# Performance work log

Measured on AMD Instinct MI355X. Metric: run time of the kernel, lower is better.

The kernel has to match this reference:

```python
"""Hybrid bidirectional encoder trunk: DEPTH layers of parallel head groups.

Each layer: RMSNorm -> one combined input projection whose columns are split among
three head groups (A: grouped-query attention with per-head RMS-normalised q/k and
2-D axial rotary over the token grid; B: multi-head latent attention with low-rank
compressed q/kv and a decoupled axial-rotary key shared across heads; C: differential
attention with learned lambda and symmetric ALiBi) -> concatenation over head groups
-> one output projection -> residual add; then RMSNorm -> gated MLP with a centred
depthwise width-3 convolution between up-projection and activation -> residual add.
A final RMSNorm closes the trunk.

Input  x: (BATCH, SEQ, D_MODEL) float32; per-layer weights stacked on a leading DEPTH axis.
Output   : (BATCH, SEQ, D_MODEL).
"""
import math
import jax, jax.numpy as jnp
from jax import lax
import numpy as np

D_MODEL = 1024
BATCH = 8
SEQ = 4096
DEPTH = 2

GRID_W = 64
Q_BLOCK = 128
HEAD_DIM = 64
N_HEADS_A = 8
N_KV_A = 2
N_HEADS_B = 4
MLA_Q_RANK = 192
MLA_KV_RANK = 128
MLA_NOPE = 64
MLA_ROPE = 32
MLA_V = 64
N_HEADS_C = 4
DIFF_QK = 32
DIFF_V = 64
D_FF = 2816
CONV_W = 3
ROPE_BASE = 10000.0
EPS = 1e-6
A_WIDTH = N_HEADS_A * HEAD_DIM + 2 * N_KV_A * HEAD_DIM
B_WIDTH = MLA_Q_RANK + MLA_KV_RANK + MLA_ROPE
C_WIDTH = 2 * N_HEADS_C * 2 * DIFF_QK + N_HEADS_C * DIFF_V
IN_WIDTH = A_WIDTH + B_WIDTH + C_WIDTH
MIX_WIDTH = N_HEADS_A * HEAD_DIM + N_HEADS_B * MLA_V + N_HEADS_C * DIFF_V


def rmsnorm(x, g):
    xf = x.astype(jnp.float32)
    y = xf * lax.rsqrt(jnp.mean(xf * xf, axis=-1, keepdims=True) + EPS)
    return (y * g.astype(jnp.float32)).astype(x.dtype)


def softmax_f32(logits, scale, dtype):
    return jax.nn.softmax(logits.astype(jnp.float32) * scale, axis=-1).astype(dtype)


def axial_rope_tables(rows, cols, dim):
    nf = dim // 4
    inv = ROPE_BASE ** (-jnp.arange(nf, dtype=jnp.float32) / nf)
    ar = rows.astype(jnp.float32)[:, None] * inv
    ac = cols.astype(jnp.float32)[:, None] * inv
    return (jnp.cos(ar), jnp.sin(ar), jnp.cos(ac), jnp.sin(ac))


def _rotate(v, c, s):
    h = v.shape[-1] // 2
    v1, v2 = v[..., :h], v[..., h:]
    return jnp.concatenate([v1 * c - v2 * s, v2 * c + v1 * s], axis=-1)


def apply_axial_rope(x, tabs):
    S = x.shape[1]
    shp = (S,) + (1,) * (x.ndim - 3) + (-1,)
    cr, sr, cc, sc = [t.reshape(shp) for t in tabs]
    xf = x.astype(jnp.float32)
    half = x.shape[-1] // 2
    out = jnp.concatenate([_rotate(xf[..., :half], cr, sr), _rotate(xf[..., half:], cc, sc)], axis=-1)
    return out.astype(x.dtype)


def to_blocks(x):
    B, S = x.shape[:2]
    return jnp.moveaxis(x.reshape((B, S // Q_BLOCK, Q_BLOCK) + x.shape[2:]), 1, 0)


def from_blocks(o):
    nb, B, blk = o.shape[:3]
    return jnp.moveaxis(o, 0, 1).reshape((B, nb * blk) + o.shape[3:])


def gqa_axial_mixer(qa, ka, va, q_gain, k_gain, tabs):
    B, S, _ = qa.shape
    G = N_HEADS_A // N_KV_A
    q = apply_axial_rope(rmsnorm(qa.reshape(B, S, N_HEADS_A, HEAD_DIM), q_gain), tabs)
    k = apply_axial_rope(rmsnorm(ka.reshape(B, S, N_KV_A, HEAD_DIM), k_gain), tabs)
    v = va.reshape(B, S, N_KV_A, HEAD_DIM)
    scale = HEAD_DIM ** -0.5

    def block(qb):
        qg = qb.reshape(qb.shape[0], Q_BLOCK, N_KV_A, G, HEAD_DIM)
        logits = jnp.einsum('bqkgd,bskd->bkgqs', qg, k)
        p = softmax_f32(logits, scale, v.dtype)
        o = jnp.einsum('bkgqs,bskd->bqkgd', p, v)
        return o.reshape(qb.shape[0], Q_BLOCK, N_HEADS_A * HEAD_DIM)

    return from_blocks(lax.map(block, to_blocks(q)))


def mla_mixer(cq, ckv, kr, q_gain, w_uq, kv_gain, w_ukv, tabs):
    B, S, _ = cq.shape
    q = (rmsnorm(cq, q_gain) @ w_uq).reshape(B, S, N_HEADS_B, MLA_NOPE + MLA_ROPE)
    qn = q[..., :MLA_NOPE]
    qr = apply_axial_rope(q[..., MLA_NOPE:], tabs)
    kv = (rmsnorm(ckv, kv_gain) @ w_ukv).reshape(B, S, N_HEADS_B, MLA_NOPE + MLA_V)
    kn, v = kv[..., :MLA_NOPE], kv[..., MLA_NOPE:]
    kr = apply_axial_rope(kr, tabs)
    scale = (MLA_NOPE + MLA_ROPE) ** -0.5

    def block(args):
        qnb, qrb = args
        logits = jnp.einsum('bqhd,bshd->bhqs', qnb, kn) + jnp.einsum('bqhr,bsr->bhqs', qrb, kr)
        p = softmax_f32(logits, scale, v.dtype)
        return jnp.einsum('bhqs,bshe->bqhe', p, v)

    o = from_blocks(lax.map(block, (to_blocks(qn), to_blocks(qr))))
    return o.reshape(B, S, N_HEADS_B * MLA_V)


def diff_alibi_mixer(qc, kc, vc, lq1, lk1, lq2, lk2, subln, lam_init, pos):
    B, S, _ = qc.shape
    q = qc.reshape(B, S, N_HEADS_C, 2, DIFF_QK)
    k = kc.reshape(B, S, N_HEADS_C, 2, DIFF_QK)
    v = vc.reshape(B, S, N_HEADS_C, DIFF_V)
    f32 = jnp.float32
    lam = (jnp.exp(jnp.sum(lq1.astype(f32) * lk1.astype(f32)))
           - jnp.exp(jnp.sum(lq2.astype(f32) * lk2.astype(f32))) + lam_init)
    slopes = 2.0 ** (-8.0 * jnp.arange(1, N_HEADS_C + 1, dtype=f32) / N_HEADS_C)
    scale = DIFF_QK ** -0.5

    def block(args):
        qb, qp = args
        logits = jnp.einsum('bqhid,bshid->bhiqs', qb, k).astype(f32) * scale
        bias = -slopes[:, None, None, None] * jnp.abs(qp[:, None] - pos[None, :])[None, None]
        p = jax.nn.softmax(logits + bias, axis=-1)
        a = (p[:, :, 0] - lam * p[:, :, 1]).astype(v.dtype)
        return jnp.einsum('bhqs,bshe->bqhe', a, v)

    o = from_blocks(lax.map(block, (to_blocks(q), pos.reshape(S // Q_BLOCK, Q_BLOCK))))
    o = rmsnorm(o, subln) * (1.0 - lam_init)
    return o.reshape(B, S, N_HEADS_C * DIFF_V)


def conv_gated_mlp(h, w_up, conv_w, conv_b, w_down):
    u = h @ w_up
    up = jnp.pad(u, ((0, 0), (1, 1), (0, 0)))
    u = up[:, :-2] * conv_w[0] + up[:, 1:-1] * conv_w[1] + up[:, 2:] * conv_w[2] + conv_b
    g, val = u[..., :D_FF], u[..., D_FF:]
    return (jax.nn.silu(g) * val) @ w_down


def setup_inputs(seed: int = 0) -> dict:
    key = jax.random.key(seed)
    ks = jax.random.split(key, 21)

    def nrm(k, shape, scale):
        return scale * jax.random.normal(k, shape, jnp.float32)

    def gain(k, shape):
        return 1.0 + 0.02 * jax.random.normal(k, shape, jnp.float32)

    L = DEPTH
    return dict(
        x=jax.random.normal(ks[0], (BATCH, SEQ, D_MODEL), jnp.float32),
        norm_attn=gain(ks[1], (L, D_MODEL)),
        w_in=nrm(ks[2], (L, D_MODEL, IN_WIDTH), D_MODEL ** -0.5),
        q_norm_a=gain(ks[3], (L, HEAD_DIM)),
        k_norm_a=gain(ks[4], (L, HEAD_DIM)),
        q_a_norm_b=gain(ks[5], (L, MLA_Q_RANK)),
        w_uq_b=nrm(ks[6], (L, MLA_Q_RANK, N_HEADS_B * (MLA_NOPE + MLA_ROPE)), MLA_Q_RANK ** -0.5),
        kv_a_norm_b=gain(ks[7], (L, MLA_KV_RANK)),
        w_ukv_b=nrm(ks[8], (L, MLA_KV_RANK, N_HEADS_B * (MLA_NOPE + MLA_V)), MLA_KV_RANK ** -0.5),
        lambda_q1_c=nrm(ks[9], (L, DIFF_QK), 0.1),
        lambda_k1_c=nrm(ks[10], (L, DIFF_QK), 0.1),
        lambda_q2_c=nrm(ks[11], (L, DIFF_QK), 0.1),
        lambda_k2_c=nrm(ks[12], (L, DIFF_QK), 0.1),
        subln_c=gain(ks[13], (L, DIFF_V)),
        w_out=nrm(ks[14], (L, MIX_WIDTH, D_MODEL), MIX_WIDTH ** -0.5),
        norm_ffn=gain(ks[15], (L, D_MODEL)),
        w_up=nrm(ks[16], (L, D_MODEL, 2 * D_FF), D_MODEL ** -0.5),
        conv_w=nrm(ks[17], (L, CONV_W, 2 * D_FF), CONV_W ** -0.5),
        conv_b=nrm(ks[18], (L, 2 * D_FF), 0.01),
        w_down=nrm(ks[19], (L, D_FF, D_MODEL), D_FF ** -0.5),
        final_norm=gain(ks[20], (D_MODEL,)),
    )


def reference(x, norm_attn, w_in, q_norm_a, k_norm_a, q_a_norm_b, w_uq_b, kv_a_norm_b, w_ukv_b,
              lambda_q1_c, lambda_k1_c, lambda_q2_c, lambda_k2_c, subln_c, w_out,
              norm_ffn, w_up, conv_w, conv_b, w_down, final_norm):
    B, S, _ = x.shape
    ROWS = S // GRID_W
    rows = jnp.repeat(jnp.arange(ROWS, dtype=jnp.int32), GRID_W)
    cols = jnp.tile(jnp.arange(GRID_W, dtype=jnp.int32), ROWS)
    tabs_a = axial_rope_tables(rows, cols, HEAD_DIM)
    tabs_b = axial_rope_tables(rows, cols, MLA_ROPE)
    pos = jnp.arange(S, dtype=jnp.float32)
    sizes = [N_HEADS_A * HEAD_DIM, N_KV_A * HEAD_DIM, N_KV_A * HEAD_DIM,
             MLA_Q_RANK, MLA_KV_RANK, MLA_ROPE,
             N_HEADS_C * 2 * DIFF_QK, N_HEADS_C * 2 * DIFF_QK, N_HEADS_C * DIFF_V]
    splits = [int(c) for c in np.cumsum(sizes)[:-1]]

    for l in range(DEPTH):
        lam_init = 0.8 - 0.6 * math.exp(-0.3 * l)
        h = rmsnorm(x, norm_attn[l])
        z = h @ w_in[l]
        qa, ka, va, cq, ckv, kr, qc, kc, vc = jnp.split(z, splits, axis=-1)
        o_a = gqa_axial_mixer(qa, ka, va, q_norm_a[l], k_norm_a[l], tabs_a)
        o_b = mla_mixer(cq, ckv, kr, q_a_norm_b[l], w_uq_b[l], kv_a_norm_b[l], w_ukv_b[l], tabs_b)
        o_c = diff_alibi_mixer(qc, kc, vc, lambda_q1_c[l], lambda_k1_c[l], lambda_q2_c[l],
                               lambda_k2_c[l], subln_c[l], lam_init, pos)
        x = x + jnp.concatenate([o_a, o_b, o_c], axis=-1) @ w_out[l]
        h = rmsnorm(x, norm_ffn[l])
        x = x + conv_gated_mlp(h, w_up[l], conv_w[l], conv_b[l], w_down[l])

    return rmsnorm(x, final_norm)
```

## Files before the change

kernel.hip:

```cpp
#include <hip/hip_runtime.h>
#include <hip/hip_cooperative_groups.h>
#include <stdint.h>
#include <math.h>
#include <stdio.h>
namespace cg = cooperative_groups;

typedef unsigned short bf16_t;
typedef short bf16x8 __attribute__((ext_vector_type(8)));
typedef short s16x4 __attribute__((ext_vector_type(4)));
typedef float f32x4 __attribute__((ext_vector_type(4)));
typedef float f32x16 __attribute__((ext_vector_type(16)));
typedef unsigned u32x4 __attribute__((ext_vector_type(4)));
typedef unsigned u32x2 __attribute__((ext_vector_type(2)));
typedef __bf16 bf2_t __attribute__((ext_vector_type(2)));
typedef float f32x2 __attribute__((ext_vector_type(2)));
#define DI __device__ __forceinline__

constexpr int M_TOK = 32768, SEQ = 4096, DM = 1024, INW = 1888, INWP = 2048, DFF = 2816, DFF2 = 5632;
constexpr float EPS = 1e-6f;
constexpr float LOG2E = 1.4426950408889634f;
constexpr int NTHR = 512, NWAVE = NTHR / 64;
constexpr int XLD = 1024 + 64, ALD = DFF + 64;

constexpr size_t SZ_WIN = (size_t)2 * INWP * XLD * 2, SZ_WUQ = (size_t)2 * 512 * 192 * 2, SZ_WUKV = (size_t)2 * 512 * 128 * 2,
                 SZ_WOUT = (size_t)2 * 1024 * XLD * 2, SZ_WUP = (size_t)2 * DFF2 * XLD * 2, SZ_WDN = (size_t)2 * 1024 * ALD * 2;
constexpr size_t OFF_WIN = 0, OFF_WUQ = OFF_WIN + SZ_WIN, OFF_WUKV = OFF_WUQ + SZ_WUQ, OFF_WOUT = OFF_WUKV + SZ_WUKV,
                 OFF_WUP = OFF_WOUT + SZ_WOUT, OFF_WDN = OFF_WUP + SZ_WUP, OFF_TAB = OFF_WDN + SZ_WDN, OFF_XB = OFF_TAB + 16384;
constexpr size_t OFF_SSX = OFF_XB + (size_t)M_TOK * XLD * 2, OFF_SSCQ = OFF_SSX + (size_t)M_TOK * 16 * 4, OFF_SSCKV = OFF_SSCQ + (size_t)M_TOK * 4 * 4,
                 OFF_BIG = OFF_SSCKV + (size_t)M_TOK * 2 * 4;
constexpr size_t OFF_QA = OFF_BIG, OFF_KA = OFF_QA + (size_t)M_TOK * 512 * 2,
                 OFF_VA = OFF_KA + (size_t)M_TOK * 128 * 2, OFF_CQ = OFF_VA + (size_t)M_TOK * 128 * 2, OFF_CKV = OFF_CQ + (size_t)M_TOK * 192 * 2,
                 OFF_QB = OFF_CKV + (size_t)M_TOK * 128 * 2, OFF_KB = OFF_QB + (size_t)M_TOK * 384 * 2, OFF_VB = OFF_KB + (size_t)M_TOK * 384 * 2,
                 OFF_QC = OFF_VB + (size_t)M_TOK * 256 * 2, OFF_KC = OFF_QC + (size_t)M_TOK * 256 * 2, OFF_VC = OFF_KC + (size_t)M_TOK * 256 * 2,
                 OFF_MIX = OFF_VC + (size_t)M_TOK * 256 * 2, OFF_END1 = OFF_MIX + (size_t)M_TOK * XLD * 2;
constexpr size_t OFF_ACT = OFF_BIG, OFF_END2 = OFF_ACT + (size_t)M_TOK * ALD * 2;
static_assert(OFF_END1 <= (size_t)512 * 1024 * 1024 && OFF_END2 <= (size_t)512 * 1024 * 1024, "workspace");

struct Params {
    const float *x, *norm_attn, *w_in, *qn_a, *kn_a, *qan_b, *w_uq, *kvn_b, *w_ukv, *lq1, *lk1, *lq2, *lk2, *subln, *w_out, *norm_ffn, *w_up,
        *conv_w, *conv_b, *w_down, *final_norm;
    float* out;
    unsigned char* ws;
};

DI unsigned pk2(float a, float b) { f32x2 v = {a, b}; bf2_t r = __builtin_convertvector(v, bf2_t); return __builtin_bit_cast(unsigned, r); }
DI void unpack8(u32x4 r, float* v) {
    v[0] = __uint_as_float(r.x << 16); v[1] = __uint_as_float(r.x & 0xffff0000u);
    v[2] = __uint_as_float(r.y << 16); v[3] = __uint_as_float(r.y & 0xffff0000u);
    v[4] = __uint_as_float(r.z << 16); v[5] = __uint_as_float(r.z & 0xffff0000u);
    v[6] = __uint_as_float(r.w << 16); v[7] = __uint_as_float(r.w & 0xffff0000u);
}
DI u32x4 pack8(const float* v) { u32x4 r; r.x = pk2(v[0], v[1]); r.y = pk2(v[2], v[3]); r.z = pk2(v[4], v[5]); r.w = pk2(v[6], v[7]); return r; }
DI int tid_opaque(int wv) { int t; asm volatile("v_mbcnt_lo_u32_b32 %0, -1, 0\n\tv_mbcnt_hi_u32_b32 %0, -1, %0" : "=v"(t)); return t | (wv << 6); }
DI int bid_opaque() { int b = blockIdx.x; asm volatile("" : "+s"(b)); return b; }
DI float shflx(float v, int mask, int lane) { return __int_as_float(__builtin_amdgcn_ds_bpermute((lane ^ mask) << 2, __float_as_int(v))); }
DI float wave_sum(float v, int lane) {
#pragma unroll
    for (int o = 32; o >= 1; o >>= 1) v += shflx(v, o, lane);
    return v;
}

template <bool UPPERM>
DI void prep_weight(const float* __restrict__ W, const float* __restrict__ gain, bf16_t* __restrict__ Wt, int ldw, int K, int N, int Npad, int gtid, int gthreads) {
    const int total = Npad * (K / 8);
    for (int idx = gtid; idx < total; idx += gthreads) {
        const int n = idx % Npad, kc = idx / Npad;
        int ns = n;
        if (UPPERM) { const int j = n >> 8, r = n & 255; ns = (r < 128) ? (128 * j + r) : (DFF + 128 * j + r - 128); }
        float v[8];
#pragma unroll
        for (int j = 0; j < 8; ++j) { const int k = kc * 8 + j; v[j] = (n < N) ? W[(size_t)k * N + ns] * (gain ? gain[k] : 1.0f) : 0.f; }
        *(u32x4*)(Wt + (size_t)n * ldw + kc * 8) = pack8(v);
    }
}

DI void convert_x(const float* X, bf16_t* XB, float* SSX, int wv) {
    const int tid_ = tid_opaque(wv);
    const int lane = tid_ & 63, gw = bid_opaque() * NWAVE + (tid_ >> 6), nw = gridDim.x * NWAVE;
    for (int row = gw; row < M_TOK; row += nw) {
        const f32x4* xr = (const f32x4*)(X + (size_t)row * 1024);
        float ss = 0.f;
#pragma unroll
        for (int i = 0; i < 4; ++i) {
            const f32x4 v = xr[lane + 64 * i];
            ss += v[0] * v[0] + v[1] * v[1] + v[2] * v[2] + v[3] * v[3];
            u32x2 w; w.x = pk2(v[0], v[1]); w.y = pk2(v[2], v[3]);
            *(u32x2*)(XB + (size_t)row * XLD + (lane + 64 * i) * 4) = w;
        }
        ss = wave_sum(ss, lane);
        if (lane < 16) SSX[(size_t)row * 16 + lane] = (lane == 0) ? ss : 0.f;
    }
}
DI void final_norm(const bf16_t* XB, float* Out, const float* __restrict__ g, const float* SSX, int wv) {
    const int tid_ = tid_opaque(wv);
    const int lane = tid_ & 63, gw = bid_opaque() * NWAVE + (tid_ >> 6), nw = gridDim.x * NWAVE;
    for (int row = gw; row < M_TOK; row += nw) {
        float ss = (lane < 16) ? SSX[(size_t)row * 16 + lane] : 0.f;
        ss = wave_sum(ss, lane);
        const float rstd = rsqrtf(ss * (1.0f / 1024.0f) + EPS);
        f32x4* orow = (f32x4*)(Out + (size_t)row * 1024);
#pragma unroll
        for (int i = 0; i < 4; ++i) {
            const u32x2 w = *(const u32x2*)(XB + (size_t)row * XLD + (lane + 64 * i) * 4);
            f32x4 r; r[0] = __uint_as_float(w.x << 16); r[1] = __uint_as_float(w.x & 0xffff0000u); r[2] = __uint_as_float(w.y << 16); r[3] = __uint_as_float(w.y & 0xffff0000u);
            const f32x4 gv = ((const f32x4*)g)[lane + 64 * i];
            orow[lane + 64 * i] = r * rstd * gv;
        }
    }
}
DI float row_rstd(const float* ssx, int m) {
    const f32x4* pp = (const f32x4*)(ssx + (size_t)m * 16);
    const f32x4 a = (pp[0] + pp[1]) + (pp[2] + pp[3]);
    return rsqrtf(((a[0] + a[1]) + (a[2] + a[3])) * (1.0f / 1024.0f) + EPS);
}

constexpr int GSTR = 128, GOP = 256 * GSTR;
constexpr int SMEM_BYTES = 4 * GOP;
constexpr int SMEM_CONV = 256 * 132 * 4;
constexpr int SMEM_TOTAL = SMEM_CONV > SMEM_BYTES ? SMEM_CONV : SMEM_BYTES;

DI void gemm_mainloop(const bf16_t* __restrict__ Ab, const unsigned (&aoff)[4], const bool (&av)[4], const bf16_t* __restrict__ Bb, unsigned boff, int ldb, int nk, unsigned char* smem, f32x4 (&acc)[8][4], int tid) {
    const int lane = tid & 63, wid = tid >> 6, wr = wid >> 2, wc = wid & 3;
    const int lrow = tid >> 3, lc = tid & 7;
    u32x4 ra[4], rb[4];
#pragma unroll
    for (int i = 0; i < 8; ++i)
#pragma unroll
        for (int j = 0; j < 4; ++j) acc[i][j] = (f32x4){0.f, 0.f, 0.f, 0.f};
    const u32x4 zero4 = {0u, 0u, 0u, 0u};
#define G_LOAD(KT) { _Pragma("unroll") for (int i = 0; i < 4; ++i) { const u32x4 t_ = *(const u32x4*)((const unsigned char*)Ab + (size_t)(aoff[i] + (unsigned)((KT) * 128))); ra[i] = av[i] ? t_ : zero4; rb[i] = *(const u32x4*)((const unsigned char*)Bb + (size_t)(boff + (unsigned)(i * 128 * ldb) + (unsigned)((KT) * 128))); } }
#define G_WRITE(BUF) { int so_ = (BUF) * 2 * GOP + wboff; asm volatile("" : "+v"(so_)); unsigned char* wb_ = smem + so_; _Pragma("unroll") for (int i = 0; i < 4; ++i) { *(u32x4*)(wb_ + i * 64 * GSTR) = ra[i]; *(u32x4*)(wb_ + GOP + i * 64 * GSTR) = rb[i]; } }
    const int wboff = lrow * GSTR + ((lc ^ (lrow & 7)) << 4);
    const int foff = (lane & 15) * GSTR;
    const int fsw[2] = {(((lane >> 4)) ^ (lane & 7)) << 4, (((lane >> 4) + 4) ^ (lane & 7)) << 4};
    G_LOAD(0);
    G_WRITE(0);
    __syncthreads();
    for (int kt = 0; kt < nk; ++kt) {
        { const int kl = (kt + 1 < nk) ? kt + 1 : nk - 1; G_LOAD(kl); }
        const unsigned char* sa = smem + (kt & 1) * 2 * GOP + wr * 128 * GSTR + foff;
        const unsigned char* sb = smem + (kt & 1) * 2 * GOP + GOP + wc * 64 * GSTR + foff;
        int so_ = ((kt + 1) & 1) * 2 * GOP + wboff; asm volatile("" : "+v"(so_));
        unsigned char* wb_ = smem + so_;
#pragma unroll
        for (int kk = 0; kk < 2; ++kk) {
            bf16x8 af[8], bfr[4];
#pragma unroll
            for (int i = 0; i < 4; ++i) bfr[i] = *(const bf16x8*)(sb + i * 16 * GSTR + fsw[kk]);
#pragma unroll
            for (int i = 0; i < 8; ++i) af[i] = *(const bf16x8*)(sa + i * 16 * GSTR + fsw[kk]);
#pragma unroll
            for (int mi = 0; mi < 8; ++mi) {
#pragma unroll
                for (int ni = 0; ni < 4; ++ni) acc[mi][ni] = __builtin_amdgcn_mfma_f32_16x16x32_bf16(bfr[ni], af[mi], acc[mi][ni], 0, 0, 0);
                if (kk == 1) { if (mi < 4) *(u32x4*)(wb_ + mi * 64 * GSTR) = ra[mi]; else *(u32x4*)(wb_ + GOP + (mi - 4) * 64 * GSTR) = rb[mi - 4]; }
            }
        }
        __builtin_amdgcn_sched_group_barrier(0x008, 32, 0);
#pragma unroll
        for (int g = 0; g < 8; ++g) { __builtin_amdgcn_sched_group_barrier(0x008, 4, 0); __builtin_amdgcn_sched_group_barrier(0x200, 1, 0); }
        __syncthreads();
    }
#undef G_LOAD
#undef G_WRITE
}

template <class Epi>
DI void gemm_tile(const bf16_t* __restrict__ A, int lda, const bf16_t* __restrict__ Bt, int ldb, int K, int m0, int n0, unsigned char* smem, const Epi& epi, int wv) {
    const int tid = tid_opaque(wv), lane = tid & 63, wid = tid >> 6, wr = wid >> 2, wc = wid & 3;
    const int lrow = tid >> 3, lc = tid & 7;
    unsigned aoff[4];
    const bool av[4] = {true, true, true, true};
#pragma unroll
    for (int i = 0; i < 4; ++i) aoff[i] = (unsigned)((lrow + 64 * i) * lda + lc * 8) * 2u;
    const unsigned boff = (unsigned)(lrow * ldb + lc * 8) * 2u;
    f32x4 acc[8][4];
    gemm_mainloop(A + (size_t)m0 * lda, aoff, av, Bt + (size_t)n0 * ldb, boff, ldb, K / 64, smem, acc, tid);
    epi(acc, m0 + wr * 128, n0 + wc * 64, lane);
}

template <class Epi>
DI void gemm_phase(const bf16_t* A, int lda, const bf16_t* Bt, int ldb, int K, int Mrows, int Ncols, unsigned char* smem, const Epi& epi, int wv) {
    const int nN = Ncols / 256, nM = Mrows / 256;
    const int bid = bid_opaque(), G = gridDim.x;
    const int xcd = bid & 7, lb = bid >> 3, nlb = G >> 3, mper = nM >> 3, nloc = mper * nN;
    for (int j = lb; j < nloc; j += nlb) {
        const int g = j / (4 * nN), rem = j - g * 4 * nN;
        const int mt = xcd * mper + g * 4 + (rem & 3), nt = rem >> 2;
        gemm_tile(A, lda, Bt, ldb, K, mt * 256, nt * 256, smem, epi, wv);
    }
}

DI float dot4(f32x4 a) { return (a[0] * a[0] + a[1] * a[1]) + (a[2] * a[2] + a[3] * a[3]); }
DI void st4bf(bf16_t* dst, f32x4 v) { u32x2 w; w.x = pk2(v[0], v[1]); w.y = pk2(v[2], v[3]); *(u32x2*)dst = w; }

template <bool XIN_F32>
struct EpiResid2 {
    const float* Xin; bf16_t* XB; float* SSX;
    DI void operator()(const f32x4 (&acc)[8][4], int mb, int nb, int lane) const {
        const int q = lane >> 4;
#pragma unroll
        for (int mi = 0; mi < 8; ++mi) {
            const int m = mb + mi * 16 + (lane & 15);
            float ss = 0.f;
#pragma unroll
            for (int ni = 0; ni < 4; ++ni) {
                const int col = nb + ni * 16 + q * 4;
                bf16_t* xb = XB + (size_t)m * XLD + col;
                f32x4 r;
                if (XIN_F32) r = *(const f32x4*)(Xin + (size_t)m * 1024 + col);
                else { const u32x2 w = *(const u32x2*)xb; r[0] = __uint_as_float(w.x << 16); r[1] = __uint_as_float(w.x & 0xffff0000u); r[2] = __uint_as_float(w.y << 16); r[3] = __uint_as_float(w.y & 0xffff0000u); }
                r += acc[mi][ni];
                st4bf(xb, r);
                ss += dot4(r);
            }
            ss += shflx(ss, 16, lane); ss += shflx(ss, 32, lane);
            if (q == 0) SSX[(size_t)m * 16 + (nb >> 6)] = ss;
        }
    }
};

struct EpiInProj {
    const float *ssx, *tab, *gq, *gk;
    bf16_t *QA, *KA, *VA, *CQ, *CKV, *KB, *QC, *KC, *VC;
    float *sscq, *ssckv;
    DI void operator()(const f32x4 (&acc)[8][4], int mb, int nb, int lane) const {
        const int q = lane >> 4, ml = lane & 15;
        const float qsA = 0.125f * LOG2E, qsC = 0.17677669529663687f * LOG2E;
        if (nb < 640) {
            const bool isq = nb < 512;
            const int head = isq ? (nb >> 6) : ((nb - 512) >> 6);
            const float* g = isq ? gq : gk;
            f32x4 gv[4];
#pragma unroll
            for (int ni = 0; ni < 4; ++ni) gv[ni] = *(const f32x4*)(g + ni * 16 + q * 4);
#pragma unroll
            for (int mi = 0; mi < 8; ++mi) {
                const int m = mb + mi * 16 + ml, b = m >> 12, s = m & 4095;
                const float rs = row_rstd(ssx, m);
                f32x4 v[4];
                float ss = 0.f;
#pragma unroll
                for (int ni = 0; ni < 4; ++ni) { v[ni] = acc[mi][ni] * rs; ss += dot4(v[ni]); }
                ss += shflx(ss, 16, lane); ss += shflx(ss, 32, lane);
                const float r2 = rsqrtf(ss * (1.0f / 64.0f) + EPS);
#pragma unroll
                for (int ni = 0; ni < 4; ++ni) v[ni] = v[ni] * r2 * gv[ni];
                const float* tr = tab + (s >> 6) * 16 + q * 4;
                const float* tq = tab + (s & 63) * 16 + q * 4;
                const f32x4 c0 = *(const f32x4*)tr, s0 = *(const f32x4*)(tr + 1024), c1 = *(const f32x4*)tq, s1 = *(const f32x4*)(tq + 1024);
                f32x4 o0 = v[0] * c0 - v[1] * s0, o1 = v[1] * c0 + v[0] * s0, o2 = v[2] * c1 - v[3] * s1, o3 = v[3] * c1 + v[2] * s1;
                bf16_t* dst;
                if (isq) { o0 *= qsA; o1 *= qsA; o2 *= qsA; o3 *= qsA; dst = QA + ((size_t)(b * 8 + head) * SEQ + s) * 64 + q * 4; }
                else dst = KA + ((size_t)(b * 2 + head) * SEQ + s) * 64 + q * 4;
                st4bf(dst, o0); st4bf(dst + 16, o1); st4bf(dst + 32, o2); st4bf(dst + 48, o3);
            }
        } else if (nb < 768) {
            const int head = (nb - 640) >> 6;
#pragma unroll
            for (int mi = 0; mi < 8; ++mi) {
                const int m = mb + mi * 16 + ml, b = m >> 12, s = m & 4095;
                const float rs = row_rstd(ssx, m);
                bf16_t* dst = VA + ((size_t)(b * 2 + head) * SEQ + s) * 64 + q * 4;
#pragma unroll
                for (int ni = 0; ni < 4; ++ni) st4bf(dst + ni * 16, acc[mi][ni] * rs);
            }
        } else {
            const bool sq = nb < 1088;
#pragma unroll
            for (int mi = 0; mi < 8; ++mi) {
                const int m = mb + mi * 16 + ml, b = m >> 12, s = m & 4095;
                const float rs = row_rstd(ssx, m);
                float ss = 0.f;
#pragma unroll
                for (int ni = 0; ni < 4; ++ni) {
                    const int n16 = nb + ni * 16;
                    f32x4 v = acc[mi][ni] * rs;
                    if (n16 < 960) { st4bf(CQ + (size_t)m * 192 + (n16 - 768) + q * 4, v); ss += dot4(v); }
                    else if (n16 < 1088) { st4bf(CKV + (size_t)m * 128 + (n16 - 960) + q * 4, v); ss += dot4(v); }
                    else if (n16 < 1120) {
                        f32x4 pr;
#pragma unroll
                        for (int i = 0; i < 4; ++i) pr[i] = shflx(v[i], 32, lane);
                        const int pos = (n16 >= 1104) ? (s & 63) : (s >> 6);
                        const float* tc = tab + 2048 + pos * 8 + (q & 1) * 4;
                        const f32x4 c = *(const f32x4*)tc, sn = *(const f32x4*)(tc + 512);
                        const f32x4 o = (q < 2) ? (v * c - pr * sn) : (v * c + pr * sn);
#pragma unroll
                        for (int hh = 0; hh < 4; ++hh) st4bf(KB + ((size_t)(b * 4 + hh) * SEQ + s) * 96 + 64 + (n16 - 1088) + q * 4, o);
                    } else if (n16 < 1376) { const int c = n16 - 1120 + q * 4; st4bf(QC + ((size_t)(b * 4 + (c >> 6)) * SEQ + s) * 64 + (c & 63), v * qsC); }
                    else if (n16 < 1632) { const int c = n16 - 1376 + q * 4; st4bf(KC + ((size_t)(b * 4 + (c >> 6)) * SEQ + s) * 64 + (c & 63), v); }
                    else if (n16 < 1888) { const int c = n16 - 1632 + q * 4; st4bf(VC + ((size_t)(b * 4 + (c >> 6)) * SEQ + s) * 64 + (c & 63), v); }
                }
                if (sq) {
                    ss += shflx(ss, 16, lane); ss += shflx(ss, 32, lane);
                    if (q == 0) { if (nb < 960) sscq[(size_t)m * 4 + ((nb - 768) >> 6)] = ss; else ssckv[(size_t)m * 2 + ((nb - 960) >> 6)] = ss; }
                }
            }
        }
    }
};
struct EpiMlaQ {
    bf16_t* QB; const float* tab; const float* sscq; float qscale;
    DI void operator()(const f32x4 (&acc)[8][4], int mb, int nb, int lane) const {
#pragma unroll
        for (int mi = 0; mi < 8; ++mi) {
            const int m = mb + mi * 16 + (lane & 15), q = lane >> 4, b = m >> 12, s = m & 4095;
            const f32x4 sp = *(const f32x4*)(sscq + (size_t)m * 4);
            const float rs = rsqrtf((sp[0] + sp[1] + sp[2]) * (1.0f / 192.0f) + EPS) * qscale;
#pragma unroll
            for (int ni = 0; ni < 4; ++ni) {
                const int nt = nb + ni * 16;
                if (nt >= 384) continue;
                const int head = nt / 96, dt = nt - head * 96;
                f32x4 v = acc[mi][ni] * rs;
                f32x4 pr;
#pragma unroll
                for (int i = 0; i < 4; ++i) pr[i] = shflx(v[i], 32, lane);
                if (dt >= 64) {
                    const int pos = (dt >= 80) ? (s & 63) : (s >> 6);
                    const float* tc = tab + 2048 + pos * 8 + (q & 1) * 4;
                    const f32x4 c = *(const f32x4*)tc, sn = *(const f32x4*)(tc + 512);
                    v = (q < 2) ? (v * c - pr * sn) : (v * c + pr * sn);
                }
                st4bf(QB + ((size_t)(b * 4 + head) * SEQ + s) * 96 + dt + q * 4, v);
            }
        }
    }
};
struct EpiMlaKV {
    bf16_t* KB; bf16_t* VB; const float* ssckv;
    DI void operator()(const f32x4 (&acc)[8][4], int mb, int nb, int lane) const {
#pragma unroll
        for (int mi = 0; mi < 8; ++mi) {
            const int m = mb + mi * 16 + (lane & 15), b = m >> 12, s = m & 4095;
            const f32x2 sp = *(const f32x2*)(ssckv + (size_t)m * 2);
            const float rs = rsqrtf((sp[0] + sp[1]) * (1.0f / 128.0f) + EPS);
#pragma unroll
            for (int ni = 0; ni < 4; ++ni) {
// ... 4 lines not shown
                else st4bf(VB + rowi * 64 + (d - 64), acc[mi][ni] * rs);
            }
        }
    }
};

DI void up_conv_tile(const bf16_t* __restrict__ XB, const bf16_t* __restrict__ Wt, const float* __restrict__ ssx, const float* __restrict__ cw, const float* __restrict__ cb,
                     bf16_t* __restrict__ ACT, int b, int jt, int nt, unsigned char* smem, int wv) {
    const int tid = tid_opaque(wv), lane = tid & 63, wid = tid >> 6, wr = wid >> 2, wc = wid & 3;
    const int lrow = tid >> 3, lc = tid & 7;
    const int tbase = jt * 254 - 1;
    unsigned aoff[4];
    bool av[4];
#pragma unroll
    for (int i = 0; i < 4; ++i) {
        const int tl = tbase + lrow + 64 * i;
        av[i] = (unsigned)tl < 4096u;
        const int tc = tl < 0 ? 0 : (tl > 4095 ? 4095 : tl);
        aoff[i] = (unsigned)(tc * XLD + lc * 8) * 2u;
    }
    const unsigned boff = (unsigned)(lrow * XLD + lc * 8) * 2u;
    f32x4 acc[8][4];
    gemm_mainloop(XB + (size_t)b * SEQ * XLD, aoff, av, Wt + (size_t)nt * 256 * XLD, boff, XLD, 16, smem, acc, tid);
    float* T = (float*)smem;
    const int q = lane >> 4, ml = lane & 15;
    float rs[8];
#pragma unroll
    for (int mi = 0; mi < 8; ++mi) {
        const int tl = tbase + wr * 128 + mi * 16 + ml;
        const int tc = tl < 0 ? 0 : (tl > 4095 ? 4095 : tl);
        rs[mi] = row_rstd(ssx, b * SEQ + tc);
    }
#pragma unroll
    for (int h = 0; h < 2; ++h) {
        if ((wc & 1) == h) {
#pragma unroll
            for (int mi = 0; mi < 8; ++mi)
#pragma unroll
                for (int ni = 0; ni < 4; ++ni) *(f32x4*)(T + (wr * 128 + mi * 16 + ml) * 132 + (wc >> 1) * 64 + ni * 16 + q * 4) = acc[mi][ni] * rs[mi];
        }
        __syncthreads();
        {
            const int cq = tid & 15, rg = tid >> 4, ch = nt * 128 + h * 64 + cq * 4;
            const f32x4 wg0 = *(const f32x4*)(cw + ch), wg1 = *(const f32x4*)(cw + DFF2 + ch), wg2 = *(const f32x4*)(cw + 2 * DFF2 + ch), bg = *(const f32x4*)(cb + ch);
            const f32x4 wv0 = *(const f32x4*)(cw + DFF + ch), wv1 = *(const f32x4*)(cw + DFF2 + DFF + ch), wv2 = *(const f32x4*)(cw + 2 * DFF2 + DFF + ch), bv = *(const f32x4*)(cb + DFF + ch);
            const int r0 = rg * 8, rm = r0 > 0 ? r0 - 1 : 0;
            f32x4 gm = *(const f32x4*)(T + rm * 132 + cq * 4), vm = *(const f32x4*)(T + rm * 132 + 64 + cq * 4);
            f32x4 g0 = *(const f32x4*)(T + r0 * 132 + cq * 4), v0 = *(const f32x4*)(T + r0 * 132 + 64 + cq * 4);
#pragma unroll
            for (int rr = 0; rr < 8; ++rr) {
                const int r = r0 + rr, rp = r < 255 ? r + 1 : 255;
                const f32x4 gp = *(const f32x4*)(T + rp * 132 + cq * 4), vp = *(const f32x4*)(T + rp * 132 + 64 + cq * 4);
                const f32x4 gg = wg0 * gm + wg1 * g0 + wg2 * gp + bg;
                const f32x4 vv = wv0 * vm + wv1 * v0 + wv2 * vp + bv;
                f32x4 o;
#pragma unroll
                for (int e = 0; e < 4; ++e) o[e] = gg[e] * __builtin_amdgcn_rcpf(1.0f + __builtin_amdgcn_exp2f(-LOG2E * gg[e])) * vv[e];
                const int tl = tbase + r;
                if (r >= 1 && r <= 254 && tl <= 4095) st4bf(ACT + ((size_t)b * SEQ + tl) * ALD + ch, o);
                gm = g0; g0 = gp; vm = v0; v0 = vp;
            }
        }
        __syncthreads();
    }
}
DI void up_conv_phase(const bf16_t* XB, const bf16_t* Wt, const float* ssx, const float* cw, const float* cb, bf16_t* ACT, unsigned char* smem, int wv) {
    constexpr int NT = DFF / 128, MT = 17;
    const int bid = bid_opaque(), G = gridDim.x;
    const int xcd = bid & 7, lb = bid >> 3, nlb = G >> 3, nloc = MT * NT, full = (MT / 4) * 4 * NT, gs = MT - (MT / 4) * 4;
    for (int j = lb; j < nloc; j += nlb) {
        int jt, nt;
        if (j < full) { const int g = j / (4 * NT), rem = j - g * 4 * NT; jt = g * 4 + (rem & 3); nt = rem >> 2; }
        else { const int j2 = j - full; jt = (MT / 4) * 4 + j2 % gs; nt = j2 / gs; }
        up_conv_tile(XB, Wt, ssx, cw, cb, ACT, xcd, jt, nt, smem, wv);
    }
}

constexpr int ATT_STAGE = 64 * 208 + 8192;

template <int DQK, bool DIFF>
DI void attn_tile(const unsigned char* cur, int kt, f32x16 (&O)[DIFF ? 2 : 1][2], float (&mrun)[DIFF ? 2 : 1], float (&lsum)[DIFF ? 2 : 1], const bf16x8 (&qf)[DIFF ? 2 : 1][DIFF ? 2 : DQK / 16],
               int kfo, int vfo0, int vfo1, float qpos, float slope2, int h) {
    constexpr int NQT = DIFF ? 2 : 1, KS = DIFF ? 2 : DQK / 16, KSTR = DQK * 2 + 16;
        bf16x8 kfr[2][KS], vfr[2][2][2];
#pragma unroll
        for (int kh = 0; kh < 2; ++kh)
#pragma unroll
            for (int ks = 0; ks < KS; ++ks) kfr[kh][ks] = *(const bf16x8*)(cur + kfo + kh * 32 * KSTR + (ks * 16) * 2);
        if (!DIFF) {
#pragma unroll
            for (int kh = 0; kh < 2; ++kh)
#pragma unroll
                for (int s2 = 0; s2 < 2; ++s2)
#pragma unroll
                    for (int d = 0; d < 2; ++d) {
                        const unsigned char* va = cur + (d ? vfo1 : vfo0) + (kh * 32 + 16 * s2) * 128;
                        const s16x4 lo = __builtin_amdgcn_ds_read_tr16_b64_v4i16((__attribute__((address_space(3))) s16x4*)(va));
                        const s16x4 hi = __builtin_amdgcn_ds_read_tr16_b64_v4i16((__attribute__((address_space(3))) s16x4*)(va + 8 * 128));
                        vfr[kh][s2][d] = __builtin_shufflevector(lo, hi, 0, 1, 2, 3, 4, 5, 6, 7);
                    }
        }
        __builtin_amdgcn_sched_barrier(0);
#pragma unroll
        for (int qt = 0; qt < NQT; ++qt) {
            bf16x8 pf[2][2];
            f32x16 S[2];
#pragma unroll
            for (int kh = 0; kh < 2; ++kh) {
#pragma unroll
                for (int i = 0; i < 16; ++i) S[kh][i] = 0.f;
#pragma unroll
                for (int ks = 0; ks < KS; ++ks) S[kh] = __builtin_amdgcn_mfma_f32_32x32x16_bf16(kfr[kh][ks], qf[qt][ks], S[kh], 0, 0, 0);
            }
            if (DIFF && qt == 0) {
#pragma unroll
                for (int kh = 0; kh < 2; ++kh)
#pragma unroll
                    for (int ks = 0; ks < KS; ++ks) kfr[kh][ks] = *(const bf16x8*)(cur + kfo + kh * 32 * KSTR + (32 + ks * 16) * 2);
            }
            if (DIFF) {
                const float d0 = qpos - (float)(kt * 64 + 4 * h);
#pragma unroll
                for (int kh = 0; kh < 2; ++kh)
#pragma unroll
                    for (int i = 0; i < 16; ++i) S[kh][i] -= slope2 * fabsf(d0 - (float)(kh * 32 + (i & 3) + 8 * (i >> 2)));
            }
            float mx = __builtin_elementwise_maximum(S[0][0], S[1][0]);
#pragma unroll
            for (int i = 1; i < 16; ++i) mx = __builtin_elementwise_maximum(mx, __builtin_elementwise_maximum(S[0][i], S[1][i]));
            { const auto sw = __builtin_amdgcn_permlane32_swap(__float_as_uint(mx), __float_as_uint(mx), false, false); mx = __builtin_elementwise_maximum(__uint_as_float(sw[0]), __uint_as_float(sw[1])); }
            const float rel = mx - mrun[qt];
            const bool need = (rel > 8.0f) || (kt == 0 && rel < -8.0f);
            if (__builtin_amdgcn_ballot_w64(need) != 0ull) {
                const float delta = need ? rel : 0.f;
                const float alpha = (kt == 0) ? 1.0f : __builtin_amdgcn_exp2f(-delta);
                mrun[qt] += delta;
                lsum[qt] *= alpha;
#pragma unroll
                for (int d = 0; d < 2; ++d)
#pragma unroll
                    for (int i = 0; i < 16; ++i) O[qt][d][i] *= alpha;
            }
            float ps = 0.f;
            if (__builtin_amdgcn_ballot_w64(mrun[qt] != 0.f) != 0ull) {
#pragma unroll
                for (int kh = 0; kh < 2; ++kh)
#pragma unroll
                    for (int i = 0; i < 16; ++i) { const float pv = __builtin_amdgcn_exp2f(S[kh][i] - mrun[qt]); S[kh][i] = pv; ps += pv; }
            } else {
#pragma unroll
                for (int kh = 0; kh < 2; ++kh)
#pragma unroll
                    for (int i = 0; i < 16; ++i) { const float pv = __builtin_amdgcn_exp2f(S[kh][i]); S[kh][i] = pv; ps += pv; }
            }
            lsum[qt] += ps;
#pragma unroll
            for (int kh = 0; kh < 2; ++kh)
#pragma unroll
                for (int s2 = 0; s2 < 2; ++s2) {
                    u32x4 w;
                    w.x = pk2(S[kh][8 * s2 + 0], S[kh][8 * s2 + 1]); w.y = pk2(S[kh][8 * s2 + 2], S[kh][8 * s2 + 3]);
                    w.z = pk2(S[kh][8 * s2 + 4], S[kh][8 * s2 + 5]); w.w = pk2(S[kh][8 * s2 + 6], S[kh][8 * s2 + 7]);
                    pf[kh][s2] = __builtin_bit_cast(bf16x8, w);
                }
#pragma unroll
            for (int kh = 0; kh < 2; ++kh)
#pragma unroll
                for (int s2 = 0; s2 < 2; ++s2)
#pragma unroll
                    for (int d = 0; d < 2; ++d) {
                        if (DIFF) {
                            const unsigned char* va = cur + (d ? vfo1 : vfo0) + (kh * 32 + 16 * s2) * 128;
                            const s16x4 lo = __builtin_amdgcn_ds_read_tr16_b64_v4i16((__attribute__((address_space(3))) s16x4*)(va));
                            const s16x4 hi = __builtin_amdgcn_ds_read_tr16_b64_v4i16((__attribute__((address_space(3))) s16x4*)(va + 8 * 128));
                            vfr[kh][s2][d] = __builtin_shufflevector(lo, hi, 0, 1, 2, 3, 4, 5, 6, 7);
                        }
                        O[qt][d] = __builtin_amdgcn_mfma_f32_32x32x16_bf16(vfr[kh][s2][d], pf[kh][s2], O[qt][d], 0, 0, 0);
                    }
            if (DIFF) __builtin_amdgcn_sched_barrier(0);
        }
}

template <int DQK, bool DIFF>
DI void attn_unit(const bf16_t* __restrict__ Qg, const bf16_t* __restrict__ Kg, const bf16_t* __restrict__ Vg, int q0, bf16_t* __restrict__ outp,
                  float slope2, float lam, float outmul, const float* __restrict__ subln, unsigned char* smem, int wv) {
    constexpr int NQT = DIFF ? 2 : 1, KS = DIFF ? 2 : DQK / 16, KSTR = DQK * 2 + 16, CPR = DQK / 8, KCH = (64 * CPR + NTHR - 1) / NTHR, KBYTES = 64 * 208;
    const int tid = tid_opaque(wv), lane = tid & 63, wid = tid >> 6, r = lane & 31, h = lane >> 5;
    const int qrow = q0 + wid * 32 + r;
    bf16x8 qf[NQT][KS];
#pragma unroll
    for (int qt = 0; qt < NQT; ++qt)
#pragma unroll
        for (int ks = 0; ks < KS; ++ks) qf[qt][ks] = *(const bf16x8*)(Qg + (size_t)qrow * DQK + qt * 32 + ks * 16 + h * 8);
    f32x16 O[NQT][2];
    float mrun[NQT], lsum[NQT];
#pragma unroll
    for (int qt = 0; qt < NQT; ++qt) {
        mrun[qt] = 0.f; lsum[qt] = 0.f;
#pragma unroll
        for (int d = 0; d < 2; ++d)
#pragma unroll
            for (int i = 0; i < 16; ++i) O[qt][d][i] = 0.f;
    }
    int koff[KCH], voff;
    bool kval[KCH];
#pragma unroll
    for (int i = 0; i < KCH; ++i) { const int id = tid + NTHR * i, key = id / CPR, c = id % CPR; koff[i] = key * KSTR + c * 16; kval[i] = id < 64 * CPR; }
    { const int key = tid >> 3, c = tid & 7; voff = KBYTES + key * 128 + ((c ^ (((key >> 1) & 1) << 2)) * 16); }
    u32x4 rk[KCH], rv;
#pragma unroll
    for (int i = 0; i < KCH; ++i) if (kval[i]) rk[i] = *(const u32x4*)(Kg + (size_t)(tid + NTHR * i) * 8);
    rv = *(const u32x4*)(Vg + (size_t)tid * 8);
#pragma unroll
    for (int i = 0; i < KCH; ++i) if (kval[i]) *(u32x4*)(smem + koff[i]) = rk[i];
    *(u32x4*)(smem + voff) = rv;
    __syncthreads();
    const int kfo = r * KSTR + h * 16;
    const int qq = (lane >> 2) & 3;
    const int colb0 = ((qq >> 1) & 1) * 64 + 32 * ((lane >> 4) & 1) + 8 * (lane & 3);
    const int vfo0 = KBYTES + (4 * h + qq) * 128 + colb0, vfo1 = KBYTES + (4 * h + qq) * 128 + (colb0 ^ 64);
    const float qpos = (float)qrow;

    u32x4 rk2[KCH], rv2;
#define AT_LOAD(RK, RV, T) { const int tn_ = (T) < SEQ / 64 ? (T) : SEQ / 64 - 1; _Pragma("unroll") for (int i = 0; i < KCH; ++i) RK[i] = *(const u32x4*)(Kg + (size_t)tn_ * 64 * DQK + (size_t)(kval[i] ? tid + NTHR * i : tid) * 8);     RV = *(const u32x4*)(Vg + (size_t)tn_ * 64 * 64 + (size_t)tid * 8); }
#define AT_WRITE(RK, RV, SO) { _Pragma("unroll") for (int i = 0; i < KCH; ++i) if (kval[i]) *(u32x4*)(smem + (SO) + koff[i]) = RK[i]; *(u32x4*)(smem + (SO) + voff) = RV; }
    AT_LOAD(rk2, rv2, 1);
    for (int kt = 0; kt < SEQ / 64; kt += 2) {
        AT_LOAD(rk, rv, kt + 2);
        attn_tile<DQK, DIFF>(smem, kt, O, mrun, lsum, qf, kfo, vfo0, vfo1, qpos, slope2, h);
        AT_WRITE(rk2, rv2, ATT_STAGE);
        __syncthreads();
        AT_LOAD(rk2, rv2, kt + 3);
        attn_tile<DQK, DIFF>(smem + ATT_STAGE, kt + 1, O, mrun, lsum, qf, kfo, vfo0, vfo1, qpos, slope2, h);
        AT_WRITE(rk, rv, 0);
        __syncthreads();
    }
#undef AT_LOAD
#undef AT_WRITE
    const int tid2 = tid_opaque(wv), lane2 = tid2 & 63;
    const int h2 = lane2 >> 5;
    float inv[NQT];
#pragma unroll
    for (int qt = 0; qt < NQT; ++qt) { const float lt = lsum[qt] + shflx(lsum[qt], 32, lane2); inv[qt] = 1.0f / lt; }
    float o[2][16];
    if (DIFF) {
        float ss = 0.f;
#pragma unroll
        for (int d = 0; d < 2; ++d)
#pragma unroll
            for (int i = 0; i < 16; ++i) { const float x = O[0][d][i] * inv[0] - lam * (O[NQT - 1][d][i] * inv[NQT - 1]); o[d][i] = x; ss += x * x; }
        ss += shflx(ss, 32, lane2);
        const float rstd = rsqrtf(ss * (1.0f / 64.0f) + EPS) * outmul;
#pragma unroll
        for (int d = 0; d < 2; ++d)
#pragma unroll
            for (int i = 0; i < 16; ++i) o[d][i] *= rstd * subln[d * 32 + (i & 3) + 8 * (i >> 2) + 4 * h2];
    } else {
#pragma unroll
        for (int d = 0; d < 2; ++d)
#pragma unroll
            for (int i = 0; i < 16; ++i) o[d][i] = O[0][d][i] * inv[0];
    }
    const int qrow2 = q0 + (lane2 & 31) + ((tid2 >> 6) << 5);
    bf16_t* orow = outp + (size_t)qrow2 * XLD;
#pragma unroll
    for (int d = 0; d < 2; ++d)
#pragma unroll
        for (int g = 0; g < 4; ++g) {
            u32x2 w; w.x = pk2(o[d][4 * g], o[d][4 * g + 1]); w.y = pk2(o[d][4 * g + 2], o[d][4 * g + 3]);
            *(u32x2*)(orow + d * 32 + 8 * g + 4 * h2) = w;
        }
}

DI void attn_phase(const Params& p, int layer, float lam_init, float outmul, unsigned char* smem, int wv) {
    unsigned char* ws = p.ws;
    const bf16_t *QA = (const bf16_t*)(ws + OFF_QA), *KA = (const bf16_t*)(ws + OFF_KA), *VA = (const bf16_t*)(ws + OFF_VA), *QB = (const bf16_t*)(ws + OFF_QB),
                 *KB = (const bf16_t*)(ws + OFF_KB), *VB = (const bf16_t*)(ws + OFF_VB), *QC = (const bf16_t*)(ws + OFF_QC), *KC = (const bf16_t*)(ws + OFF_KC),
                 *VC = (const bf16_t*)(ws + OFF_VC);
    bf16_t* MIX = (bf16_t*)(ws + OFF_MIX);
    float s1 = 0.f, s2 = 0.f;
    for (int j = 0; j < 32; ++j) { s1 += p.lq1[layer * 32 + j] * p.lk1[layer * 32 + j]; s2 += p.lq2[layer * 32 + j] * p.lk2[layer * 32 + j]; }
    const float lam = __int_as_float(__builtin_amdgcn_readfirstlane(__float_as_int(expf(s1) - expf(s2) + lam_init)));
    for (int v = bid_opaque(); v < 2048; v += gridDim.x) {
        const int base = v & ~255, i = v & 255, j = i >> 3;
        const int u = base + ((i & 7) * 2 + (j >> 4)) * 16 + (j & 15);
        if (u < 512) {
            const int qb = u & 15, hh = (u >> 4) & 3, b = u >> 6;
            const size_t ro = (size_t)(b * 4 + hh) * SEQ * 64;
            const float slope2 = __int_as_float(__builtin_amdgcn_readfirstlane(__float_as_int(exp2f(-2.0f * (float)(hh + 1)) * LOG2E)));
            attn_unit<64, true>(QC + ro, KC + ro, VC + ro, qb * 256, MIX + (size_t)b * SEQ * XLD + 768 + hh * 64, slope2, lam, outmul,
                                p.subln + layer * 64, smem, wv);
        } else if (u < 1024) {
            const int w = u - 512, qb = w & 15, hh = (w >> 4) & 3, b = w >> 6;
            const size_t rq = (size_t)(b * 4 + hh) * SEQ;
            attn_unit<96, false>(QB + rq * 96, KB + rq * 96, VB + rq * 64, qb * 256, MIX + (size_t)b * SEQ * XLD + 512 + hh * 64, 0.f, 0.f, 0.f, nullptr, smem, wv);
        } else {
            const int w = u - 1024, qb = w & 15, hh = (w >> 4) & 7, b = w >> 7;
            const size_t rq = (size_t)(b * 8 + hh) * SEQ, rk = (size_t)(b * 2 + (hh >> 2)) * SEQ;
            attn_unit<64, false>(QA + rq * 64, KA + rk * 64, VA + rk * 64, qb * 256, MIX + (size_t)b * SEQ * XLD + hh * 64, 0.f, 0.f, 0.f, nullptr, smem, wv);
        }
    }
}

__global__ void __launch_bounds__(NTHR, 2) mega(Params p) {
    extern __shared__ __attribute__((aligned(16))) unsigned char smem[];
    cg::grid_group grid = cg::this_grid();
    unsigned char* ws = p.ws;
    const int gtid = blockIdx.x * NTHR + threadIdx.x, gthreads = gridDim.x * NTHR;
    const int wv = __builtin_amdgcn_readfirstlane((int)(threadIdx.x >> 6));
    bf16_t* XB = (bf16_t*)(ws + OFF_XB);
    float* SSX = (float*)(ws + OFF_SSX);
    float* tab = (float*)(ws + OFF_TAB);

    for (int l = 0; l < 2; ++l) {
        prep_weight<false>(p.w_in + (size_t)l * 1024 * INW, p.norm_attn + l * 1024, (bf16_t*)(ws + OFF_WIN) + (size_t)l * INWP * XLD, XLD, 1024, INW, INWP, gtid, gthreads);
        prep_weight<false>(p.w_uq + (size_t)l * 192 * 384, p.qan_b + l * 192, (bf16_t*)(ws + OFF_WUQ) + (size_t)l * 512 * 192, 192, 192, 384, 512, gtid, gthreads);
        prep_weight<false>(p.w_ukv + (size_t)l * 128 * 512, p.kvn_b + l * 128, (bf16_t*)(ws + OFF_WUKV) + (size_t)l * 512 * 128, 128, 128, 512, 512, gtid, gthreads);
        prep_weight<false>(p.w_out + (size_t)l * 1024 * 1024, nullptr, (bf16_t*)(ws + OFF_WOUT) + (size_t)l * 1024 * XLD, XLD, 1024, 1024, 1024, gtid, gthreads);
        prep_weight<true>(p.w_up + (size_t)l * 1024 * DFF2, p.norm_ffn + l * 1024, (bf16_t*)(ws + OFF_WUP) + (size_t)l * DFF2 * XLD, XLD, 1024, DFF2, DFF2, gtid, gthreads);
        prep_weight<false>(p.w_down + (size_t)l * DFF * 1024, nullptr, (bf16_t*)(ws + OFF_WDN) + (size_t)l * 1024 * ALD, ALD, DFF, 1024, 1024, gtid, gthreads);
    }
    for (int idx = gtid; idx < 1024 + 512; idx += gthreads) {
        if (idx < 1024) { const int pos = idx >> 4, f = idx & 15; const float ang = (float)pos * powf(10000.0f, -(float)f / 16.0f); tab[idx] = cosf(ang); tab[1024 + idx] = sinf(ang); }
        else { const int k = idx - 1024, pos = k >> 3, f = k & 7; const float ang = (float)pos * powf(10000.0f, -(float)f / 8.0f); tab[2048 + k] = cosf(ang); tab[2560 + k] = sinf(ang); }
    }
    convert_x(p.x, XB, SSX, wv);
    grid.sync();

    for (int l = 0; l < 2; ++l) {
        const float lam_init = __int_as_float(__builtin_amdgcn_readfirstlane(__float_as_int((l == 0) ? 0.2f : 0.35550906759096984f)));
        gemm_phase(XB, XLD, (const bf16_t*)(ws + OFF_WIN) + (size_t)l * INWP * XLD, XLD, 1024, M_TOK, INWP, smem,
                   EpiInProj{SSX, tab, p.qn_a + l * 64, p.kn_a + l * 64, (bf16_t*)(ws + OFF_QA), (bf16_t*)(ws + OFF_KA), (bf16_t*)(ws + OFF_VA), (bf16_t*)(ws + OFF_CQ),
                             (bf16_t*)(ws + OFF_CKV), (bf16_t*)(ws + OFF_KB), (bf16_t*)(ws + OFF_QC), (bf16_t*)(ws + OFF_KC), (bf16_t*)(ws + OFF_VC),
                             (float*)(ws + OFF_SSCQ), (float*)(ws + OFF_SSCKV)}, wv);
        grid.sync();
        gemm_phase((const bf16_t*)(ws + OFF_CQ), 192, (const bf16_t*)(ws + OFF_WUQ) + (size_t)l * 512 * 192, 192, 192, M_TOK, 512, smem,
                   EpiMlaQ{(bf16_t*)(ws + OFF_QB), tab, (const float*)(ws + OFF_SSCQ), 0.10206207261596575f * LOG2E}, wv);
        gemm_phase((const bf16_t*)(ws + OFF_CKV), 128, (const bf16_t*)(ws + OFF_WUKV) + (size_t)l * 512 * 128, 128, 128, M_TOK, 512, smem,
                   EpiMlaKV{(bf16_t*)(ws + OFF_KB), (bf16_t*)(ws + OFF_VB), (const float*)(ws + OFF_SSCKV)}, wv);
        grid.sync();
        attn_phase(p, l, lam_init, __int_as_float(__builtin_amdgcn_readfirstlane(__float_as_int((l == 0) ? 0.8f : 0.64449093240903016f))), smem, wv);
        grid.sync();
        if (l == 0) gemm_phase((const bf16_t*)(ws + OFF_MIX), XLD, (const bf16_t*)(ws + OFF_WOUT) + (size_t)l * 1024 * XLD, XLD, 1024, M_TOK, 1024, smem, EpiResid2<true>{p.x, XB, SSX}, wv);
        else gemm_phase((const bf16_t*)(ws + OFF_MIX), XLD, (const bf16_t*)(ws + OFF_WOUT) + (size_t)l * 1024 * XLD, XLD, 1024, M_TOK, 1024, smem, EpiResid2<false>{nullptr, XB, SSX}, wv);
        grid.sync();
        up_conv_phase(XB, (const bf16_t*)(ws + OFF_WUP) + (size_t)l * DFF2 * XLD, SSX, p.conv_w + (size_t)l * 3 * DFF2, p.conv_b + (size_t)l * DFF2, (bf16_t*)(ws + OFF_ACT), smem, wv);
        grid.sync();
        gemm_phase((const bf16_t*)(ws + OFF_ACT), ALD, (const bf16_t*)(ws + OFF_WDN) + (size_t)l * 1024 * ALD, ALD, DFF, M_TOK, 1024, smem, EpiResid2<false>{nullptr, XB, SSX}, wv);
        grid.sync();
    }
    final_norm(XB, p.out, p.final_norm, SSX, wv);
}

extern "C" void kernel_launch(void* const* d_in, const int* in_sizes, int n_in, void* d_out, int out_size, void* d_ws, size_t ws_size, hipStream_t stream) {
    static int grid_blocks = 0;
    if (!grid_blocks) {
        int dev = 0, cus = 0, per_cu = 0;
        hipGetDevice(&dev);
        hipDeviceGetAttribute(&cus, hipDeviceAttributeMultiprocessorCount, dev);
        hipFuncSetAttribute((const void*)mega, hipFuncAttributeMaxDynamicSharedMemorySize, SMEM_TOTAL);
        hipOccupancyMaxActiveBlocksPerMultiprocessor(&per_cu, mega, NTHR, SMEM_TOTAL);
        if (per_cu > 1) per_cu = 1;
        if (per_cu < 1) per_cu = 1;
        grid_blocks = (cus * per_cu) & ~7;
    }
    Params p{};
    const float** pp = (const float**)&p;
    for (int i = 0; i < 21; ++i) pp[i] = (const float*)d_in[i];
    p.out = (float*)d_out;
    p.ws = (unsigned char*)d_ws;
    void* args[] = {&p};
    hipError_t e = hipLaunchCooperativeKernel((void*)mega, dim3(grid_blocks), dim3(NTHR), args, SMEM_TOTAL, stream);
    if (e != hipSuccess) fprintf(stderr, "cooperative launch failed: %s (grid %d)\n", hipGetErrorString(e), grid_blocks);
}
```

Before: 4.673 ms.

## Replace cooperative grid.sync with hierarchical per-XCD atomic grid barrier

```diff
diff --git a/kernel.hip b/kernel.hip
--- a/kernel.hip
+++ b/kernel.hip
@@ -34,7 +34,8 @@
                  OFF_QC = OFF_VB + (size_t)M_TOK * 256 * 2, OFF_KC = OFF_QC + (size_t)M_TOK * 256 * 2, OFF_VC = OFF_KC + (size_t)M_TOK * 256 * 2,
                  OFF_MIX = OFF_VC + (size_t)M_TOK * 256 * 2, OFF_END1 = OFF_MIX + (size_t)M_TOK * XLD * 2;
 constexpr size_t OFF_ACT = OFF_BIG, OFF_END2 = OFF_ACT + (size_t)M_TOK * ALD * 2;
-static_assert(OFF_END1 <= (size_t)512 * 1024 * 1024 && OFF_END2 <= (size_t)512 * 1024 * 1024, "workspace");
+constexpr size_t OFF_BAR = ((OFF_END1 > OFF_END2 ? OFF_END1 : OFF_END2) + 255) & ~(size_t)255;
+static_assert(OFF_BAR + 16384 <= (size_t)512 * 1024 * 1024, "workspace");
 
 struct Params {
     const float *x, *norm_attn, *w_in, *qn_a, *kn_a, *qan_b, *w_uq, *kvn_b, *w_ukv, *lq1, *lk1, *lq2, *lk2, *subln, *w_out, *norm_ffn, *w_up,
@@ -645,6 +646,42 @@
     }
 }
 
+#define GB_XCNT(j) (64 * (j))
+#define GB_XSUB(j) (1024 + 64 * (j))
+#define GB_XGEN(j) (2048 + 64 * (j))
+#define GB_TOP 3072
+#define GB_TOPGEN 3136
+constexpr int GB_WORDS = 3200;
+DI unsigned gb_ld(unsigned* p) { return __hip_atomic_load(p, __ATOMIC_RELAXED, __HIP_MEMORY_SCOPE_AGENT); }
+DI unsigned gb_add(unsigned* p) { return __hip_atomic_fetch_add(p, 1u, __ATOMIC_RELAXED, __HIP_MEMORY_SCOPE_AGENT); }
+DI unsigned gb_xcc() { return (unsigned)__builtin_amdgcn_s_getreg((3 << 11) | 20) & 0xFu; }
+#define GB_SPIN(cond) { unsigned sp_ = 0; while (cond) { __builtin_amdgcn_s_sleep(1); if (++sp_ > (1u << 24)) break; } }
+DI void grid_bar(unsigned* bar, unsigned x, unsigned nloc, unsigned nx, unsigned& ep, int wv) {
+    asm volatile("s_waitcnt vmcnt(0)" ::: "memory");
+    __syncthreads();
+    asm volatile("" : "+s"(nloc), "+s"(nx), "+s"(x));
+    unsigned epl = ep; asm volatile("" : "+s"(epl));
+    if (tid_opaque(wv) == 0) {
+        const unsigned old = gb_add(&bar[GB_XSUB(x)]);
+        if (old + 1u == (epl + 1u) * nloc) {
+            __builtin_amdgcn_fence(__ATOMIC_RELEASE, "agent");
+            asm volatile("s_waitcnt vmcnt(0)" ::: "memory");
+            const unsigned og = gb_add(&bar[GB_TOP]);
+            if (og + 1u == (epl + 1u) * nx) gb_add(&bar[GB_TOPGEN]);
+            else GB_SPIN(gb_ld(&bar[GB_TOPGEN]) == epl);
+            __builtin_amdgcn_fence(__ATOMIC_ACQUIRE, "agent");
+            gb_add(&bar[GB_XGEN(x)]);
+            asm volatile("s_waitcnt vmcnt(0)" ::: "memory");
+        } else {
+            GB_SPIN(gb_ld(&bar[GB_XGEN(x)]) == epl);
+            __builtin_amdgcn_fence(__ATOMIC_ACQUIRE, "agent");
+            asm volatile("s_waitcnt vmcnt(0)" ::: "memory");
+        }
+    }
+    ep += 1u;
+    __syncthreads();
+}
+
 __global__ void __launch_bounds__(NTHR, 2) mega(Params p) {
     extern __shared__ __attribute__((aligned(16))) unsigned char smem[];
     cg::grid_group grid = cg::this_grid();
@@ -655,6 +692,9 @@
     float* SSX = (float*)(ws + OFF_SSX);
     float* tab = (float*)(ws + OFF_TAB);
 
+    unsigned* bar = (unsigned*)(ws + OFF_BAR);
+    const unsigned myx = gb_xcc();
+    if (threadIdx.x == 0) gb_add(&bar[GB_XCNT(myx)]);
     for (int l = 0; l < 2; ++l) {
         prep_weight<false>(p.w_in + (size_t)l * 1024 * INW, p.norm_attn + l * 1024, (bf16_t*)(ws + OFF_WIN) + (size_t)l * INWP * XLD, XLD, 1024, INW, INWP, gtid, gthreads);
         prep_weight<false>(p.w_uq + (size_t)l * 192 * 384, p.qan_b + l * 192, (bf16_t*)(ws + OFF_WUQ) + (size_t)l * 512 * 192, 192, 192, 384, 512, gtid, gthreads);
@@ -670,27 +710,30 @@
     convert_x(p.x, XB, SSX, wv);
     grid.sync();
 
+    unsigned nloc = 1u, nx = 0u, ep = 0u;
+    for (unsigned j = 0; j < 16; ++j) { const unsigned c = gb_ld(&bar[GB_XCNT(j)]); nx += (c > 0u) ? 1u : 0u; nloc = (j == myx) ? c : nloc; }
+    nloc = __builtin_amdgcn_readfirstlane(nloc > 0u ? nloc : 1u); nx = __builtin_amdgcn_readfirstlane(nx > 0u ? nx : 1u);
     for (int l = 0; l < 2; ++l) {
         const float lam_init = __int_as_float(__builtin_amdgcn_readfirstlane(__float_as_int((l == 0) ? 0.2f : 0.35550906759096984f)));
         gemm_phase(XB, XLD, (const bf16_t*)(ws + OFF_WIN) + (size_t)l * INWP * XLD, XLD, 1024, M_TOK, INWP, smem,
                    EpiInProj{SSX, tab, p.qn_a + l * 64, p.kn_a + l * 64, (bf16_t*)(ws + OFF_QA), (bf16_t*)(ws + OFF_KA), (bf16_t*)(ws + OFF_VA), (bf16_t*)(ws + OFF_CQ),
                              (bf16_t*)(ws + OFF_CKV), (bf16_t*)(ws + OFF_KB), (bf16_t*)(ws + OFF_QC), (bf16_t*)(ws + OFF_KC), (bf16_t*)(ws + OFF_VC),
                              (float*)(ws + OFF_SSCQ), (float*)(ws + OFF_SSCKV)}, wv);
-        grid.sync();
+        grid_bar(bar, myx, nloc, nx, ep, wv);
         gemm_phase((const bf16_t*)(ws + OFF_CQ), 192, (const bf16_t*)(ws + OFF_WUQ) + (size_t)l * 512 * 192, 192, 192, M_TOK, 512, smem,
                    EpiMlaQ{(bf16_t*)(ws + OFF_QB), tab, (const float*)(ws + OFF_SSCQ), 0.10206207261596575f * LOG2E}, wv);
         gemm_phase((const bf16_t*)(ws + OFF_CKV), 128, (const bf16_t*)(ws + OFF_WUKV) + (size_t)l * 512 * 128, 128, 128, M_TOK, 512, smem,
                    EpiMlaKV{(bf16_t*)(ws + OFF_KB), (bf16_t*)(ws + OFF_VB), (const float*)(ws + OFF_SSCKV)}, wv);
-        grid.sync();
+        grid_bar(bar, myx, nloc, nx, ep, wv);
         attn_phase(p, l, lam_init, __int_as_float(__builtin_amdgcn_readfirstlane(__float_as_int((l == 0) ? 0.8f : 0.64449093240903016f))), smem, wv);
-        grid.sync();
+        grid_bar(bar, myx, nloc, nx, ep, wv);
         if (l == 0) gemm_phase((const bf16_t*)(ws + OFF_MIX), XLD, (const bf16_t*)(ws + OFF_WOUT) + (size_t)l * 1024 * XLD, XLD, 1024, M_TOK, 1024, smem, EpiResid2<true>{p.x, XB, SSX}, wv);
         else gemm_phase((const bf16_t*)(ws + OFF_MIX), XLD, (const bf16_t*)(ws + OFF_WOUT) + (size_t)l * 1024 * XLD, XLD, 1024, M_TOK, 1024, smem, EpiResid2<false>{nullptr, XB, SSX}, wv);
-        grid.sync();
+        grid_bar(bar, myx, nloc, nx, ep, wv);
         up_conv_phase(XB, (const bf16_t*)(ws + OFF_WUP) + (size_t)l * DFF2 * XLD, SSX, p.conv_w + (size_t)l * 3 * DFF2, p.conv_b + (size_t)l * DFF2, (bf16_t*)(ws + OFF_ACT), smem, wv);
-        grid.sync();
+        grid_bar(bar, myx, nloc, nx, ep, wv);
         gemm_phase((const bf16_t*)(ws + OFF_ACT), ALD, (const bf16_t*)(ws + OFF_WDN) + (size_t)l * 1024 * ALD, ALD, DFF, M_TOK, 1024, smem, EpiResid2<false>{nullptr, XB, SSX}, wv);
-        grid.sync();
+        grid_bar(bar, myx, nloc, nx, ep, wv);
     }
     final_norm(XB, p.out, p.final_norm, SSX, wv);
 }
@@ -712,6 +755,7 @@
     for (int i = 0; i < 21; ++i) pp[i] = (const float*)d_in[i];
     p.out = (float*)d_out;
     p.ws = (unsigned char*)d_ws;
+    hipMemsetAsync((unsigned char*)d_ws + OFF_BAR, 0, GB_WORDS * 4, stream);
     void* args[] = {&p};
     hipError_t e = hipLaunchCooperativeKernel((void*)mega, dim3(grid_blocks), dim3(NTHR), args, SMEM_TOTAL, stream);
     if (e != hipSuccess) fprintf(stderr, "cooperative launch failed: %s (grid %d)\n", hipGetErrorString(e), grid_blocks);
```

Result: faster. 4.470 ms (-4.4%).
